# Performance work log

Measured on AMD Instinct MI355X. Metric: run time of the kernel, lower is better.

The kernel has to match this reference:

```python
"""Two-layer hybrid backbone for a flow-matching generator over latent tokens with a context prefix.

Inputs:
  x      (BATCH, SEQ, D_MODEL)      noisy latent tokens on a grid of width GRID_W (row = t // GRID_W, col = t % GRID_W)
  c      (BATCH, D_MODEL)           per-sample conditioning vector (timestep + pooled condition)
  ctx    (BATCH, CTX_LEN, D_MODEL)  un-noised context tokens, processed by the same layer weights
  c_ctx  (D_MODEL,)                 learned constant conditioning vector for context tokens
  plus all layer parameters.
Output:
  (BATCH, SEQ, D_MODEL) latent stream after the final RMSNorm.

Layer pattern: every layer = [half-step SwiGLU] -> [token mixing] -> [half-step SwiGLU], each sub-layer
pre-RMSNorm + adaLN (shift, scale, gate). Even layers mix with a short gated convolution and grouped-query
attention as parallel head groups sharing one input and one output projection; odd layers mix with
multi-head latent attention. Context tokens read only context tokens; latent tokens read context + latent.
"""
import jax
import jax.numpy as jnp
from jax import lax

D_MODEL = 2048
BATCH = 8
SEQ = 2048
DEPTH = 2

GRID_W = 64
CTX_LEN = 256
HEAD_DIM = 128
ROPE_THETA = 10000.0
EPS = 1e-6
Q_BLOCK = 128
N_MOD = 9
D_FF = 5632

CONV_CHANNELS = D_MODEL // 2
GQA_HEADS = (D_MODEL // 2) // HEAD_DIM
GQA_KV_HEADS = 2
GQA_GROUP = GQA_HEADS // GQA_KV_HEADS
HYB_IN = 3 * CONV_CHANNELS + (GQA_HEADS + 2 * GQA_KV_HEADS) * HEAD_DIM
HYB_OUT = CONV_CHANNELS + GQA_HEADS * HEAD_DIM

MLA_HEADS = D_MODEL // HEAD_DIM
MLA_Q_RANK = 768
MLA_KV_RANK = 512
MLA_NOPE = 128
MLA_ROPE = 64
MLA_V = 128
MLA_DOWN = MLA_Q_RANK + MLA_KV_RANK + MLA_ROPE
MLA_SCALE = (MLA_NOPE + MLA_ROPE) ** -0.5

N_EVEN = (DEPTH + 1) // 2
N_ODD = DEPTH // 2


def rms_norm(x, g):
    xf = x.astype(jnp.float32)
    y = xf * lax.rsqrt(jnp.mean(xf * xf, axis=-1, keepdims=True) + EPS)
    return (y * g.astype(jnp.float32)).astype(x.dtype)


def modulated_norm(h, g, shift, scale):
    return rms_norm(h, g) * (1 + scale) + shift


def swiglu(h, w_gate, w_up, w_down):
    return (jax.nn.silu(h @ w_gate) * (h @ w_up)) @ w_down


def axial_rope_tables(n_tok, dim, dtype):
    n_rows = n_tok // GRID_W
    row = jnp.repeat(jnp.arange(n_rows), GRID_W).astype(jnp.float32)
    col = jnp.tile(jnp.arange(GRID_W), n_rows).astype(jnp.float32)
    half = dim // 2
    inv = 1.0 / (ROPE_THETA ** (jnp.arange(0, half, 2, dtype=jnp.float32) / half))
    ang = jnp.concatenate([row[:, None] * inv, col[:, None] * inv], axis=-1)
    return jnp.cos(ang).astype(dtype), jnp.sin(ang).astype(dtype)


def apply_rope(x, cos, sin):
    xp = x.reshape(*x.shape[:-1], x.shape[-1] // 2, 2)
    x0, x1 = xp[..., 0], xp[..., 1]
    return jnp.stack([x0 * cos - x1 * sin, x0 * sin + x1 * cos], axis=-1).reshape(x.shape)


def short_conv3(u, w):
    up = jnp.pad(u, ((0, 0), (1, 1), (0, 0)))
    return up[:, :-2] * w[0] + up[:, 1:-1] * w[1] + up[:, 2:] * w[2]


def sweep_query_blocks(fn, *qs):
    b, t = qs[0].shape[:2]
    nb = t // Q_BLOCK
    blocks = tuple(jnp.moveaxis(q.reshape(b, nb, Q_BLOCK, *q.shape[2:]), 1, 0) for q in qs)
    out = lax.map(lambda qb: fn(*qb), blocks)
    out = jnp.moveaxis(out, 0, 1)
    return out.reshape(b, t, *out.shape[3:])


def gqa_attend(q, k, v):
    s = jnp.einsum('bqgrd,bkgd->bgrqk', q, k).astype(jnp.float32) * (HEAD_DIM ** -0.5)
    p = jax.nn.softmax(s, axis=-1).astype(v.dtype)
    return jnp.einsum('bgrqk,bkgd->bqgrd', p, v)


def mla_attend(qn, qr, kn, kr, v):
    s = (jnp.einsum('bqhd,bkhd->bhqk', qn, kn)
         + jnp.einsum('bqhr,bkr->bhqk', qr, kr)).astype(jnp.float32) * MLA_SCALE
    p = jax.nn.softmax(s, axis=-1).astype(v.dtype)
    return jnp.einsum('bhqk,bkhd->bqhd', p, v)


def conv_attn_mixer(hc, hl, w_in, conv_w, q_norm, k_norm, w_out, cos, sin, need_ctx):
    splits = [CONV_CHANNELS, 2 * CONV_CHANNELS, 3 * CONV_CHANNELS,
              3 * CONV_CHANNELS + GQA_HEADS * HEAD_DIM,
              3 * CONV_CHANNELS + (GQA_HEADS + GQA_KV_HEADS) * HEAD_DIM]

    def project(h):
        b, t = h.shape[:2]
        gate_b, gate_c, u, q, k, v = jnp.split(h @ w_in, splits, axis=-1)
        conv_out = gate_b * short_conv3(gate_c * u, conv_w)
        q = rms_norm(q.reshape(b, t, GQA_KV_HEADS, GQA_GROUP, HEAD_DIM), q_norm)
        k = rms_norm(k.reshape(b, t, GQA_KV_HEADS, HEAD_DIM), k_norm)
        v = v.reshape(b, t, GQA_KV_HEADS, HEAD_DIM)
        return conv_out, q, k, v

    b, t = hl.shape[:2]
    conv_l, ql, kl, vl = project(hl)
    ql = apply_rope(ql, cos[:, None, None], sin[:, None, None])
    kl = apply_rope(kl, cos[:, None], sin[:, None])
    conv_c, qc, kc, vc = project(hc)
    k_all = jnp.concatenate([kc, kl], axis=1)
    v_all = jnp.concatenate([vc, vl], axis=1)
    att_l = sweep_query_blocks(lambda qb: gqa_attend(qb, k_all, v_all), ql)
    out_l = jnp.concatenate([conv_l, att_l.reshape(b, t, -1)], axis=-1) @ w_out
    out_c = None
    if need_ctx:
        att_c = gqa_attend(qc, kc, vc)
        out_c = jnp.concatenate([conv_c, att_c.reshape(hc.shape[0], hc.shape[1], -1)], axis=-1) @ w_out
    return out_c, out_l


def mla_mixer(hc, hl, w_down, q_norm, kv_norm, w_uq, w_ukv, w_o, cos, sin, need_ctx):
    def project(h):
        b, t = h.shape[:2]
        cq, ckv, kr = jnp.split(h @ w_down, [MLA_Q_RANK, MLA_Q_RANK + MLA_KV_RANK], axis=-1)
        q = (rms_norm(cq, q_norm) @ w_uq).reshape(b, t, MLA_HEADS, MLA_NOPE + MLA_ROPE)
        kv = (rms_norm(ckv, kv_norm) @ w_ukv).reshape(b, t, MLA_HEADS, MLA_NOPE + MLA_V)
        qn, qr = jnp.split(q, [MLA_NOPE], axis=-1)
        kn, v = jnp.split(kv, [MLA_NOPE], axis=-1)
        return qn, qr, kn, kr, v

    b, t = hl.shape[:2]
    qnl, qrl, knl, krl, vl = project(hl)
    qrl = apply_rope(qrl, cos[:, None], sin[:, None])
    krl = apply_rope(krl, cos, sin)
    qnc, qrc, knc, krc, vc = project(hc)
    kn_all = jnp.concatenate([knc, knl], axis=1)
    kr_all = jnp.concatenate([krc, krl], axis=1)
    v_all = jnp.concatenate([vc, vl], axis=1)
    att_l = sweep_query_blocks(lambda qn_b, qr_b: mla_attend(qn_b, qr_b, kn_all, kr_all, v_all), qnl, qrl)
    out_l = att_l.reshape(b, t, -1) @ w_o
    out_c = None
    if need_ctx:
        out_c = mla_attend(qnc, qrc, knc, krc, vc).reshape(hc.shape[0], hc.shape[1], -1) @ w_o
    return out_c, out_l


def setup_inputs(seed: int = 0) -> dict:
    key = jax.random.key(seed)
    ks = iter(jax.random.split(key, 32))
    f32 = jnp.float32

    def nrm(shape, fan_in, g=1.0):
        return g * fan_in ** -0.5 * jax.random.normal(next(ks), shape, f32)

    def gain(shape):
        return 1.0 + 0.05 * jax.random.normal(next(ks), shape, f32)

    return {
        'x': jax.random.normal(next(ks), (BATCH, SEQ, D_MODEL), f32),
        'c': jax.random.normal(next(ks), (BATCH, D_MODEL), f32),
        'ctx': jax.random.normal(next(ks), (BATCH, CTX_LEN, D_MODEL), f32),
        'c_ctx': jax.random.normal(next(ks), (D_MODEL,), f32),
        'mod_w': nrm((DEPTH, D_MODEL, N_MOD * D_MODEL), D_MODEL, 0.5),
        'mod_b': 0.02 * jax.random.normal(next(ks), (DEPTH, N_MOD * D_MODEL), f32),
        'norm_ffn1': gain((DEPTH, D_MODEL)),
        'norm_mix': gain((DEPTH, D_MODEL)),
        'norm_ffn2': gain((DEPTH, D_MODEL)),
        'ffn1_w_gate': nrm((DEPTH, D_MODEL, D_FF), D_MODEL),
        'ffn1_w_up': nrm((DEPTH, D_MODEL, D_FF), D_MODEL),
        'ffn1_w_down': nrm((DEPTH, D_FF, D_MODEL), D_FF),
        'ffn2_w_gate': nrm((DEPTH, D_MODEL, D_FF), D_MODEL),
        'ffn2_w_up': nrm((DEPTH, D_MODEL, D_FF), D_MODEL),
        'ffn2_w_down': nrm((DEPTH, D_FF, D_MODEL), D_FF),
        'hyb_w_in': nrm((N_EVEN, D_MODEL, HYB_IN), D_MODEL),
        'hyb_conv_w': nrm((N_EVEN, 3, CONV_CHANNELS), 3),
        'hyb_q_norm': gain((N_EVEN, HEAD_DIM)),
        'hyb_k_norm': gain((N_EVEN, HEAD_DIM)),
        'hyb_w_out': nrm((N_EVEN, HYB_OUT, D_MODEL), HYB_OUT),
        'mla_w_down': nrm((N_ODD, D_MODEL, MLA_DOWN), D_MODEL),
        'mla_q_norm': gain((N_ODD, MLA_Q_RANK)),
        'mla_kv_norm': gain((N_ODD, MLA_KV_RANK)),
        'mla_w_uq': nrm((N_ODD, MLA_Q_RANK, MLA_HEADS * (MLA_NOPE + MLA_ROPE)), MLA_Q_RANK),
        'mla_w_ukv': nrm((N_ODD, MLA_KV_RANK, MLA_HEADS * (MLA_NOPE + MLA_V)), MLA_KV_RANK),
        'mla_w_o': nrm((N_ODD, MLA_HEADS * MLA_V, D_MODEL), MLA_HEADS * MLA_V),
        'final_norm': gain((D_MODEL,)),
    }


def reference(x, c, ctx, c_ctx, mod_w, mod_b, norm_ffn1, norm_mix, norm_ffn2,
              ffn1_w_gate, ffn1_w_up, ffn1_w_down, ffn2_w_gate, ffn2_w_up, ffn2_w_down,
              hyb_w_in, hyb_conv_w, hyb_q_norm, hyb_k_norm, hyb_w_out,
              mla_w_down, mla_q_norm, mla_kv_norm, mla_w_uq, mla_w_ukv, mla_w_o, final_norm):
    n_lat = x.shape[1]
    cos_a, sin_a = axial_rope_tables(n_lat, HEAD_DIM, x.dtype)
    cos_m, sin_m = axial_rope_tables(n_lat, MLA_ROPE, x.dtype)
    silu_c = jax.nn.silu(c)
    silu_cc = jax.nn.silu(c_ctx)
    xl, xc = x, ctx
    for layer in range(DEPTH):
        need_ctx = layer < DEPTH - 1
        m_l = jnp.split((silu_c @ mod_w[layer] + mod_b[layer])[:, None, :], N_MOD, axis=-1)
        m_c = jnp.split(silu_cc @ mod_w[layer] + mod_b[layer], N_MOD, axis=-1)
        f1 = (ffn1_w_gate[layer], ffn1_w_up[layer], ffn1_w_down[layer])
        f2 = (ffn2_w_gate[layer], ffn2_w_up[layer], ffn2_w_down[layer])

        xl = xl + 0.5 * m_l[2] * swiglu(modulated_norm(xl, norm_ffn1[layer], m_l[0], m_l[1]), *f1)
        xc = xc + 0.5 * m_c[2] * swiglu(modulated_norm(xc, norm_ffn1[layer], m_c[0], m_c[1]), *f1)

        hl = modulated_norm(xl, norm_mix[layer], m_l[3], m_l[4])
        hc = modulated_norm(xc, norm_mix[layer], m_c[3], m_c[4])
        i = layer // 2
        if layer % 2 == 0:
            mc, ml = conv_attn_mixer(hc, hl, hyb_w_in[i], hyb_conv_w[i], hyb_q_norm[i], hyb_k_norm[i],
                                     hyb_w_out[i], cos_a, sin_a, need_ctx)
        else:
            mc, ml = mla_mixer(hc, hl, mla_w_down[i], mla_q_norm[i], mla_kv_norm[i], mla_w_uq[i],
                               mla_w_ukv[i], mla_w_o[i], cos_m, sin_m, need_ctx)
        xl = xl + m_l[5] * ml

        xl = xl + 0.5 * m_l[8] * swiglu(modulated_norm(xl, norm_ffn2[layer], m_l[6], m_l[7]), *f2)
        if need_ctx:
            xc = xc + m_c[5] * mc
            xc = xc + 0.5 * m_c[8] * swiglu(modulated_norm(xc, norm_ffn2[layer], m_c[6], m_c[7]), *f2)
    return rms_norm(xl, final_norm)
```

## Files before the change

### kernel.hip

```cpp
#include <hip/hip_runtime.h>
#include <cstdio>
#include <cstdint>
__device__ __forceinline__ int hw_lane() { return (int)__builtin_amdgcn_mbcnt_hi(~0u, __builtin_amdgcn_mbcnt_lo(~0u, 0u)); }
#define FRESH_LANE(l) int l = hw_lane(); asm volatile("" : "+v"(l))
#ifndef XH
#define XH 1
#endif
#if XH
typedef _Float16 xres_t;
#else
typedef float xres_t;
#endif
typedef _Float16 xh4_t __attribute__((ext_vector_type(4)));
typedef float xf4_t __attribute__((ext_vector_type(4)));
__device__ __forceinline__ xf4_t xres_ld4(const xres_t* p) {
#if XH
    return __builtin_convertvector(*(const xh4_t*)p, xf4_t);
#else
    return *(const xf4_t*)p;
#endif
}
__device__ __forceinline__ void xres_st4(xres_t* p, xf4_t v) {
#if XH
    *(xh4_t*)p = __builtin_convertvector(v, xh4_t);
#else
    *(xf4_t*)p = v;
#endif
}
typedef _Float16 xh8_t __attribute__((ext_vector_type(8)));
typedef float xf8_t __attribute__((ext_vector_type(8)));
__device__ __forceinline__ void xres_ld8(const xres_t* p, xf4_t& a, xf4_t& b) {
#if XH
    const xf8_t v = __builtin_convertvector(*(const xh8_t*)p, xf8_t); a = (xf4_t){v[0], v[1], v[2], v[3]}; b = (xf4_t){v[4], v[5], v[6], v[7]};
#else
    a = *(const xf4_t*)p; b = *(const xf4_t*)(p + 4);
#endif
}
__device__ __forceinline__ void xres_st8(xres_t* p, xf4_t a, xf4_t b) {
#if XH
    const xf8_t v = {a[0], a[1], a[2], a[3], b[0], b[1], b[2], b[3]}; *(xh8_t*)p = __builtin_convertvector(v, xh8_t);
#else
    *(xf4_t*)p = a; *(xf4_t*)(p + 4) = b;
#endif
}
#ifndef BATCH_LOCAL
#define BATCH_LOCAL 0
#endif
namespace pg8 {
#define PG8_LAS __attribute__((address_space(3)))
typedef unsigned short bf16_t;
typedef short bf16x8 __attribute__((ext_vector_type(8)));
typedef float f32x4 __attribute__((ext_vector_type(4)));
typedef unsigned u32x4 __attribute__((ext_vector_type(4)));
constexpr int BM = 256, BK = 64, HALF = 128, HTB = HALF * BK * 2  , STAGE_BYTES = 8 * HTB, NXCD = 8, WGM = 8;

__host__ __device__ __forceinline__ int lds_byte(int r, int c) { const int st = (r >> 4) * 2 + (c >> 5), rr = r & 15, cc = c & 31, ob = rr * 64 + cc * 2; return st * 1024 + (ob ^ (((ob >> 9) & 1) << 5)); }
__host__ __device__ __forceinline__ void stage_rc(int b, int& R, int& C) { const int st = b / 1024, sb = b % 1024, swz = sb ^ (((sb >> 9) & 1) << 5); R = (st >> 1) * 16 + swz / 64; C = (st & 1) * 32 + (swz % 64) / 2; }
__host__ __device__ __forceinline__ int perm32(int rho) { const int n = rho >> 4, i = rho & 15; return 8 * (i >> 2) + 4 * n + (i & 3); }

__host__ __device__ __forceinline__ size_t img_off(int row, int col, int K) { return ((size_t)(row >> 7) * (K >> 6) + (col >> 6)) * 16384 + lds_byte(row & 127, col & 63); }
__host__ __device__ __forceinline__ int img_row_perm(int n) { const int p = n & 31; return (n & ~31) + 16 * ((p >> 2) & 1) + 4 * (p >> 3) + (p & 3); }
__host__ __device__ __forceinline__ int img_row_perm_adj(int n) { const int g = (n >> 5) & 7; return (n & ~255) + 128 * (g & 1) + 32 * (g >> 1) + (img_row_perm(n) & 31); }
struct Unit { int pm, pn, k0, kq; };
struct Gemm { const bf16_t* A; const bf16_t* Bt; int lda, ldb, nt; };

struct Sched {
    int nM, nN, nNr, nwg, G, c, mmode, kchunk, wgm, pm0, pn0, bl;
#ifdef PROBE_DOWN
    int probe_alias = 0;
#endif
    __device__ __forceinline__ void init(int nM_, int nNr_, int ksplit, int kchunk_, int mmode_, int G_, int c_, int wgm_ = WGM, int pm0_ = 0, int pn0_ = 0) { nM = nM_; nNr = nNr_; nN = nNr_ * ksplit; nwg = nM * nN; G = G_; c = c_; mmode = mmode_; kchunk = kchunk_; wgm = wgm_; pm0 = pm0_; pn0 = pn0_;
        bl = (BATCH_LOCAL && G_ == 256 && (nM_ & 7) == 0 && pm0_ == 0 && pn0_ == 0) ? 1 : 0; }
    __device__ __forceinline__ bool next(int i, Unit& u) const {
        if (bl) {
            const int x = c & 7, r = c >> 3, nMb = nM >> 3; const int L = i * (G >> 3) + r; if (L >= nMb * nN) return false;
            const int vn = L / nMb, vm = L - vn * nMb, kq = vn / nNr; u.pn = vn - kq * nNr; u.k0 = kq * kchunk; u.kq = kq;
            u.pm = 9 * x + (mmode == 0 ? vm : (mmode == 1 ? 1 + vm : 0)); return true; }
        const long L = (long)i * G + c; if (L >= nwg) return false;
        int wgid = (int)L; { const int q = nwg / NXCD, r = nwg % NXCD, xcd = wgid % NXCD, off = wgid / NXCD; wgid = (xcd < r ? xcd * (q + 1) : r * (q + 1) + (xcd - r) * q) + off; }
        const int nig = wgm * nN, gid = wgid / nig, fm = gid * wgm, gsz = (nM - fm) < wgm ? (nM - fm) : wgm;
        const int vm = fm + ((wgid % nig) % gsz), vn = (wgid % nig) / gsz;
        const int kq = vn / nNr; u.pn = pn0 + vn - kq * nNr; u.k0 = kq * kchunk; u.kq = kq;
        u.pm = (mmode == 0) ? pm0 + vm : ((mmode == 1) ? ((vm >> 3) * 9 + 1 + (vm & 7)) : vm * 9);
#ifdef PROBE_DOWN
        if (probe_alias) u.pm = 1 + (vm & 7);
#endif
        return true;
    }
};

__device__ __forceinline__ unsigned cvt_pk_bf16(float lo, float hi) { unsigned r; asm volatile("v_cvt_pk_bf16_f32 %0, %1, %2" : "=v"(r) : "v"(lo), "v"(hi)); return r; }
__device__ __forceinline__ float silu_f(float g) { return g * __builtin_amdgcn_rcpf(1.0f + __builtin_amdgcn_exp2f(-1.4426950408889634f * g)); }

struct EpiStore {
    static constexpr bool PERM = true, TWICE = false;
    bf16_t* O; int ldc;
    __device__ __forceinline__ void operator()(const f32x4 (&acc)[2][2][4][2], const Unit& u, int wr, int wc, int fr, int fq) const {
        const int row0 = u.pm * BM + wr * 64 + fr, col0 = u.pn * BM + wc * 32 + 8 * fq;
#pragma unroll
        for (int ai = 0; ai < 2; ++ai)
#pragma unroll
            for (int m = 0; m < 4; ++m) { bf16_t* rowp = O + (size_t)(row0 + ai * HALF + m * 16) * ldc + col0;
#pragma unroll
                for (int bj = 0; bj < 2; ++bj) { const f32x4 v0 = acc[ai][bj][m][0], v1 = acc[ai][bj][m][1];
                    u32x4 w; w.x = cvt_pk_bf16(v0[0], v0[1]); w.y = cvt_pk_bf16(v0[2], v0[3]); w.z = cvt_pk_bf16(v1[0], v1[1]); w.w = cvt_pk_bf16(v1[2], v1[3]);
                    *(u32x4*)(rowp + bj * HALF) = w; } }
    }
};
template <bool IMG> struct EpiSwiGLU {
    static constexpr bool PERM = true, TWICE = true;
    bf16_t* O; int ldc;
    __device__ __forceinline__ void operator()(const f32x4 (&acc)[2][2][4][2], const Unit& u, int wr, int wc, int fr, int fq) const {
        const int row0 = u.pm * BM + wr * 64 + fr, col0 = u.pn * HALF + wc * 32 + 8 * fq;
#pragma unroll
        for (int ai = 0; ai < 2; ++ai)
#pragma unroll
            for (int m = 0; m < 4; ++m) { bf16_t* rowp = IMG ? (bf16_t*)((char*)O + img_off(row0 + ai * HALF + m * 16, col0, ldc)) : O + (size_t)(row0 + ai * HALF + m * 16) * ldc + col0;
                const f32x4 g0 = acc[ai][0][m][0], g1 = acc[ai][0][m][1], u0 = acc[ai][1][m][0], u1 = acc[ai][1][m][1];
                u32x4 w;
                w.x = cvt_pk_bf16(silu_f(g0[0]) * u0[0], silu_f(g0[1]) * u0[1]); w.y = cvt_pk_bf16(silu_f(g0[2]) * u0[2], silu_f(g0[3]) * u0[3]);
                w.z = cvt_pk_bf16(silu_f(g1[0]) * u1[0], silu_f(g1[1]) * u1[1]); w.w = cvt_pk_bf16(silu_f(g1[2]) * u1[2], silu_f(g1[3]) * u1[3]);
#ifdef H_NT_STORE
                __builtin_nontemporal_store(w, (u32x4*)rowp); }
#else
                *(u32x4*)rowp = w; }
#endif
    }
};
#ifndef RES_PERM
#define RES_PERM 2
#endif
template <bool HALFC  , bool PART> struct EpiResid {
    static constexpr bool PERM = RES_PERM != 0, TWICE = false;
    xres_t* X; const float* gate; float* P; const float* xin; const float* cin;
    __device__ __forceinline__ void operator()(const f32x4 (&acc)[2][2][4][2], const Unit& u, int wr, int wc, int fr, int fq) const {
        constexpr int NS = PERM ? 4 : 16;
        constexpr int BJS = RES_PERM == 2 ? 32 : HALF;
        const int col0 = u.pn * BM + wc * (RES_PERM == 2 ? 64 : 32) + (PERM ? 8 : 4) * fq;
        const int bq = u.pm / 9, r = (u.pm - bq * 9 == 0) ? 8 : bq;
        const float* gv = gate + (size_t)r * 18432 + col0;
        f32x4 gg[2][2];
#pragma unroll
        for (int bj = 0; bj < 2; ++bj)
#pragma unroll
            for (int n = 0; n < 2; ++n) gg[bj][n] = *(const f32x4*)(gv + bj * BJS + n * NS) * (HALFC ? 0.5f : 1.0f);
        if constexpr (PART) {
            xres_t* base = (xres_t*)P + ((size_t)u.kq * 2048 + (size_t)(bq * BM + wr * 64 + fr)) * 2048 + col0;
#pragma unroll
            for (int ai = 0; ai < 2; ++ai)
#pragma unroll
                for (int m = 0; m < 4; ++m) { xres_t* rowp = base + (size_t)(ai * HALF + m * 16) * 2048;
#pragma unroll
                    for (int bj = 0; bj < 2; ++bj) {
                        if constexpr (PERM) xres_st8(rowp + bj * BJS, acc[ai][bj][m][0] * gg[bj][0], acc[ai][bj][m][1] * gg[bj][1]);
                        else { xres_st4(rowp + bj * BJS, acc[ai][bj][m][0] * gg[bj][0]); xres_st4(rowp + bj * BJS + 16, acc[ai][bj][m][1] * gg[bj][1]); } } }
        } else {
            const int row0 = u.pm * BM + wr * 64 + fr;
            const int tin = u.pm - bq * 9;
            const float* src = xin ? (tin == 0 ? cin + (size_t)(bq * 256 + wr * 64 + fr) * 2048 : xin + (size_t)(bq * 2048 + (tin - 1) * 256 + wr * 64 + fr) * 2048) + col0 : nullptr;
#pragma unroll
            for (int ai = 0; ai < 2; ++ai)
#pragma unroll
                for (int m = 0; m < 4; ++m) { xres_t* rowp = X + (size_t)(row0 + ai * HALF + m * 16) * 2048 + col0;
                    f32x4 xv[2][2];
                    if (src) { const float* srcp = src + (size_t)(ai * HALF + m * 16) * 2048;
#pragma unroll
                        for (int bj = 0; bj < 2; ++bj)
#pragma unroll
                            for (int n = 0; n < 2; ++n) xv[bj][n] = *(const f32x4*)(srcp + bj * BJS + n * NS);
                    } else {
#pragma unroll
                        for (int bj = 0; bj < 2; ++bj) {
                            if constexpr (PERM) xres_ld8(rowp + bj * BJS, xv[bj][0], xv[bj][1]);
                            else { xv[bj][0] = xres_ld4(rowp + bj * BJS); xv[bj][1] = xres_ld4(rowp + bj * BJS + 16); } }
                    }
#pragma unroll
                    for (int bj = 0; bj < 2; ++bj) {
                        if constexpr (PERM) xres_st8(rowp + bj * BJS, xv[bj][0] + acc[ai][bj][m][0] * gg[bj][0], xv[bj][1] + acc[ai][bj][m][1] * gg[bj][1]);
                        else { xres_st4(rowp + bj * BJS, xv[bj][0] + acc[ai][bj][m][0] * gg[bj][0]); xres_st4(rowp + bj * BJS + 16, xv[bj][1] + acc[ai][bj][m][1] * gg[bj][1]); } }
                    if (m & 1) asm volatile("" ::: "memory"); }
        }
    }
};

template <class Epi, bool IMGA = false, bool IMGB = false, bool KREV = false>
__device__ __forceinline__ void gemm_phase(PG8_LAS unsigned char* lds, const Gemm g, const Sched& S, const Epi& E, const int wid  ) {
    FRESH_LANE(lane);
    const int tid = wid * 64 + lane, wr = wid >> 2, wc = wid & 3, fr = lane & 15, fq = lane >> 4;
    const int nt = g.nt;
    unsigned voffA[2], voffB[2];
#pragma unroll
    for (int i = 0; i < 2; ++i) { int R, C; stage_rc(tid * 16 + i * 8192, R, C); const int Rb = Epi::PERM ? ((R & ~31) + perm32(R & 31)) : R;
        voffA[i] = IMGA ? (unsigned)(tid * 16 + i * 8192) : (unsigned)(R * g.lda + C) * 2u; voffB[i] = IMGB ? (unsigned)(tid * 16 + i * 8192) : (unsigned)(Rb * g.ldb + C) * 2u; }
    const size_t kabsA = IMGA ? (size_t)HTB : (size_t)(BK * 2), kabsB = IMGB ? (size_t)HTB : (size_t)(BK * 2);
    const size_t kstepA = KREV ? (size_t)0 - kabsA : kabsA, kstepB = KREV ? (size_t)0 - kabsB : kabsB;
#define PG8_K0A(k0) ((IMGA ? (size_t)((k0) >> 6) * HTB : (size_t)(k0) * 2) + (KREV ? (size_t)(nt - 1) * kabsA : (size_t)0))
#define PG8_K0B(k0) ((IMGB ? (size_t)((k0) >> 6) * HTB : (size_t)(k0) * 2) + (KREV ? (size_t)(nt - 1) * kabsB : (size_t)0))
    const size_t hstepA = (size_t)HALF * g.lda * 2, hstepB = (size_t)HALF * g.ldb * 2;
    const size_t tstepA = 2 * hstepA, tstepB = 2 * hstepB;
    const unsigned ldsw = (unsigned)wid * 1024u;
    const int aoff = lds_byte(wr * 64 + fr, fq * 8), boff = lds_byte(wc * 32 + fr, fq * 8);
#define PG8_SA(b, h) (((b) * 2 + (h)) * HTB)
#define PG8_SB(b, h) ((4 + (b) * 2 + (h)) * HTB)
#ifndef PG8_AUX_A
#define PG8_AUX_A 0
#endif
#ifndef PG8_AUX_B
#define PG8_AUX_B 0
#endif
#define PG8_STAGE(bufoff, gbase, voff) do { _Pragma("unroll") for (int _i = 0; _i < 2; ++_i) { \
        if ((bufoff) < 4 * HTB) __builtin_amdgcn_global_load_lds((const unsigned*)((const char*)(gbase) + (voff)[_i]), (PG8_LAS unsigned*)(lds + (bufoff) + ldsw + _i * 8192), 16, 0, PG8_AUX_A); \
// ... 698 lines not shown
}

__device__ __forceinline__ void xcd_barrier_local(const XcdBarrier& b, bool leader) {
    asm volatile("s_waitcnt vmcnt(0)" ::: "memory");
    __syncthreads();
    if (leader) {
        unsigned* bar = b.bar;
        __builtin_amdgcn_s_waitcnt(0);
        unsigned nloc = b.st[0], nx = b.st[1];
        if (nloc == 0u) { xcd_barrier_complete(bar, b.x, nloc, nx); b.st[0] = nloc; b.st[1] = nx; }
        const unsigned old = xb_add(&bar[XB_XSUB(b.x)], 1u);
        const unsigned gen = old / nloc;
        if (old + 1u == (gen + 1u) * nloc) { xb_add(&bar[XB_XGEN(b.x)], 1u); }
        else XB_SPIN(xb_ld(&bar[XB_XGEN(b.x)]) == gen, bar);
        __builtin_amdgcn_fence(__ATOMIC_ACQUIRE, "agent");
        asm volatile("s_waitcnt vmcnt(0)" ::: "memory");
    }
    __syncthreads();
}
struct Args { const float* in[27]; float* out; unsigned char* ws; int ph_lo, ph_hi; };
struct Frame {
    LAS unsigned char* lds;
    volatile LAS unsigned* MISC;
    int wave, vcu, G;
    unsigned char* ws;
};
__device__ __forceinline__ float wave_sum(float v) {
#pragma unroll
    for (int o = 1; o < 64; o <<= 1) v += __shfl_xor(v, o);
    return v;
}

#ifndef P0_LD16
#define P0_LD16 1
#endif
__device__ __forceinline__ void p0_transpose_item(const float* W, int N, bf16* WT, int dK, int k0, int n0, int drow0, LAS float* scr, int lane, int img  ) {
#if P0_LD16
    f32x4 t_[8];
    const float* wp = W + (size_t)(k0 + (lane >> 3)) * N + n0 + (lane & 7) * 4;
#pragma unroll
    for (int i = 0; i < 8; ++i) t_[i] = *(const f32x4*)(wp + (size_t)(8 * i) * N);
#pragma unroll
    for (int i = 0; i < 8; ++i) { LAS float* d = scr + (8 * i + (lane >> 3)) * 33 + (lane & 7) * 4; d[0] = t_[i].x; d[1] = t_[i].y; d[2] = t_[i].z; d[3] = t_[i].w; }
#else
    float t_[32];
    const float* wp = W + (size_t)(k0 + (lane >> 5)) * N + n0 + (lane & 31);
#pragma unroll
    for (int i = 0; i < 32; ++i) t_[i] = wp[(size_t)(2 * i) * N];
#pragma unroll
    for (int i = 0; i < 32; ++i) scr[(2 * i + (lane >> 5)) * 33 + (lane & 31)] = t_[i];
#endif
    LDS_WAIT(); asm volatile("" ::: "memory");
    const int c = lane & 7;
#pragma unroll
    for (int j = 0; j < 4; ++j) { const int n = (lane >> 3) + 8 * j; const LAS float* s = scr + (8 * c) * 33 + n;
        v4u o; o.x = pk2(s[0 * 33], s[1 * 33]); o.y = pk2(s[2 * 33], s[3 * 33]); o.z = pk2(s[4 * 33], s[5 * 33]); o.w = pk2(s[6 * 33], s[7 * 33]);
        const int dr = drow0 + n;
        if (img == 0) *(v4u*)(WT + (size_t)dr * dK + k0 + 8 * c) = o;
        else *(v4u*)((char*)WT + pg8::img_off(img == 3 ? pg8::img_row_perm_adj(dr) : (img == 2 ? pg8::img_row_perm(dr) : dr), k0 + 8 * c, dK)) = o; }
    LDS_WAIT(); asm volatile("" ::: "memory");
}
#ifndef RES_PERM
#define RES_PERM 2
#endif
static_assert(RES_PERM != 2 || IMG_H, "adjacent column halves need the image-layout weight copies");
#define IMG_RES (RES_PERM == 2 ? (IMG_H ? 48 : 0) : (RES_PERM ? IMG_PERM : IMG_NAT))
struct WDesc { int in_idx, src_off, K, N, mode; unsigned dst_mib2; int items; };
// ... 217 lines not shown
#pragma unroll
    for (int j = 0; j < 8; ++j) A[j] = *(const f32x4*)(gain + NCOL(j, lane));
#if XH && NORM16
    xh8_t vn[4];
#define FN_ISSUE(lr_) do { const xres_t* xr = X + (size_t)(((lr_) >> 11) * SROW + CTXL + ((lr_) & 2047)) * DM + lane * 8; _Pragma("unroll") for (int j = 0; j < 4; ++j) vn[j] = *(const xh8_t*)(xr + j * 512); } while (0)
#define FN_TAKE() do { _Pragma("unroll") for (int j = 0; j < 4; ++j) { const xf8_t t = __builtin_convertvector(vn[j], xf8_t); v[2 * j] = (f32x4){t[0], t[1], t[2], t[3]}; v[2 * j + 1] = (f32x4){t[4], t[5], t[6], t[7]}; } } while (0)
#elif XH
    xh4_t vn[8];
#define FN_ISSUE(lr_) do { const xres_t* xr = X + (size_t)(((lr_) >> 11) * SROW + CTXL + ((lr_) & 2047)) * DM + lane * 4; _Pragma("unroll") for (int j = 0; j < 8; ++j) vn[j] = *(const xh4_t*)(xr + j * 256); } while (0)
#define FN_TAKE() do { _Pragma("unroll") for (int j = 0; j < 8; ++j) v[j] = __builtin_convertvector(vn[j], f32x4); } while (0)
#else
    f32x4 vn[8];
#define FN_ISSUE(lr_) do { const xres_t* xr = X + (size_t)(((lr_) >> 11) * SROW + CTXL + ((lr_) & 2047)) * DM; _Pragma("unroll") for (int j = 0; j < 8; ++j) vn[j] = *(const f32x4*)(xr + NCOL(j, lane)); } while (0)
#define FN_TAKE() do { _Pragma("unroll") for (int j = 0; j < 8; ++j) v[j] = vn[j]; } while (0)
#endif
    if (gw < NB * SEQL) FN_ISSUE(gw);
    for (int lr = gw; lr < NB * SEQL; lr += NGW) {
        f32x4 v[8];
        FN_TAKE();
        const int ln = lr + NGW;
        if (ln < NB * SEQL) FN_ISSUE(ln);
        float ss = 0.f;
#pragma unroll
        for (int j = 0; j < 8; ++j) ss += (v[j].x * v[j].x + v[j].y * v[j].y) + (v[j].z * v[j].z + v[j].w * v[j].w);
        const float rstd = 1.0f / sqrtf(wave_sum(ss) * (1.0f / DM) + EPS);
        float* o = out + (size_t)lr * DM;
#pragma unroll
        for (int j = 0; j < 8; ++j) *(f32x4*)(o + NCOL(j, lane)) = v[j] * rstd * A[j];
    }
#undef FN_ISSUE
#undef FN_TAKE
}

__device__ __forceinline__ void hyb_thin(Frame& F, const float* conv_w, const float* k_gain, const int gw, const int NGW) {
    FRESH_LANE(lane); const int tid = F.wave * 64 + lane; (void)tid;

    bf16* U = (bf16*)(F.ws + WS_H); bf16* AO = (bf16*)(F.ws + WS_AO);
    const float* cosA = (const float*)(F.ws + WS_ROPE); const float* sinA = cosA + SEQL * 64;
    const bool blm = BATCH_LOCAL && F.G == 256 && NGW == 2048;
    for (int n_ = 0; n_ < (MT * 2 + NGW - 1) / NGW; ++n_) {
        const int it = blm ? gw * 18 + n_ : gw + n_ * NGW; if (it >= MT * 2) break;
        const int row = it >> 1, c0 = (it & 1) * 512 + lane * 8, s = row % SROW;
        const bool has_p = (s != 0 && s != CTXL), has_n = (s != CTXL - 1 && s != SROW - 1);
        const bf16* ur = U + (size_t)row * U_LD + c0;
        const v4u zero = (v4u){0u, 0u, 0u, 0u};
        const v4u gb = *(const v4u*)ur, gc1 = *(const v4u*)(ur + 1024), u1 = *(const v4u*)(ur + 2048);
        v4u gc0 = zero, u0 = zero, gc2 = zero, u2 = zero;
        if (has_p) { gc0 = *(const v4u*)(ur - U_LD + 1024); u0 = *(const v4u*)(ur - U_LD + 2048); }
        if (has_n) { gc2 = *(const v4u*)(ur + U_LD + 1024); u2 = *(const v4u*)(ur + U_LD + 2048); }
        float fb[8], fc0[8], fu0[8], fc1[8], fu1[8], fc2[8], fu2[8], y[8];
        unpack8(gb, fb); unpack8(gc0, fc0); unpack8(u0, fu0); unpack8(gc1, fc1); unpack8(u1, fu1); unpack8(gc2, fc2); unpack8(u2, fu2);
        const f32x4 w0a = *(const f32x4*)(conv_w + c0), w0b = *(const f32x4*)(conv_w + c0 + 4);
        const f32x4 w1a = *(const f32x4*)(conv_w + 1024 + c0), w1b = *(const f32x4*)(conv_w + 1024 + c0 + 4);
        const f32x4 w2a = *(const f32x4*)(conv_w + 2048 + c0), w2b = *(const f32x4*)(conv_w + 2048 + c0 + 4);
#pragma unroll
        for (int e = 0; e < 4; ++e) { y[e] = fb[e] * ((fc0[e] * fu0[e]) * w0a[e] + (fc1[e] * fu1[e]) * w1a[e] + (fc2[e] * fu2[e]) * w2a[e]);
            y[4 + e] = fb[4 + e] * ((fc0[4 + e] * fu0[4 + e]) * w0b[e] + (fc1[4 + e] * fu1[4 + e]) * w1b[e] + (fc2[4 + e] * fu2[4 + e]) * w2b[e]); }
        *(v4u*)(AO + (size_t)row * DM + c0) = pack8(y);
    }
    for (int n_ = 0; n_ < 5; ++n_) {
        const int sub = lane >> 4, ch = lane & 15, g = sub & 1;
        int row; bool okr;
        if (blm) { row = gw * 9 + n_ * 2 + (sub >> 1); okr = (n_ * 2 + (sub >> 1)) < 9; }
        else { const int it = gw + n_ * NGW; row = it * 2 + (sub >> 1); okr = it < MT / 2; }
        if (!okr) row = gw * 9;
        const int s = row % SROW;
        bf16* kp = U + (size_t)row * U_LD + 4096 + g * 128 + ch * 8;
        float y[8]; unpack8(*(const v4u*)kp, y);
        float ss = 0.f;
#pragma unroll
        for (int e = 0; e < 8; ++e) ss += y[e] * y[e];
        ss += __shfl_xor(ss, 1); ss += __shfl_xor(ss, 2); ss += __shfl_xor(ss, 4); ss += __shfl_xor(ss, 8);
        const float rstd = 1.0f / sqrtf(ss * (1.0f / 128.0f) + EPS);
        const f32x4 g0 = *(const f32x4*)(k_gain + ch * 8), g1 = *(const f32x4*)(k_gain + ch * 8 + 4);
#pragma unroll
        for (int e = 0; e < 4; ++e) { y[e] = y[e] * rstd * g0[e]; y[4 + e] = y[4 + e] * rstd * g1[e]; }
        if (s >= CTXL) { const int t = s - CTXL; const f32x4 c = *(const f32x4*)(cosA + t * 64 + ch * 4), sn = *(const f32x4*)(sinA + t * 64 + ch * 4);
#pragma unroll
            for (int p = 0; p < 4; ++p) { const float x0 = y[2 * p], x1 = y[2 * p + 1]; y[2 * p] = x0 * c[p] - x1 * sn[p]; y[2 * p + 1] = x0 * sn[p] + x1 * c[p]; } }
        if (okr) *(v4u*)kp = pack8(y);
    }
}

__device__ __forceinline__ void mla_thin(Frame& F, const float* q_gain, const float* kv_gain) {
    FRESH_LANE(lane); const int tid = F.wave * 64 + lane; (void)tid;
    const int gw = F.vcu * NWAVES + F.wave, NGW = F.G * NWAVES;
    bf16* CD = BATCH_LOCAL ? (bf16*)(F.ws + WS_H) + MLA_KVW : (bf16*)(F.ws + WS_CD);
    const float* cosM = (const float*)(F.ws + WS_ROPE) + 2 * SEQL * 64; const float* sinM = cosM + SEQL * 32;
    const bool blm = BATCH_LOCAL && F.G == 256;
    for (int n_ = 0; n_ < (MT + NGW - 1) / NGW; ++n_) {
        const int row = blm ? gw * 9 + n_ : gw + n_ * NGW; if (row >= MT) break;
        bf16* cd = CD + (size_t)row * CD_LD; const int s = row % SROW;
// ... 85 lines not shown
#pragma unroll
                                for (int j = 0; j < 8; ++j) v_[j] = xr[64 * j];
#pragma unroll
                                for (int j = 0; j < 8; ++j) acc_ += v_[j];
                                f32x4* o_ = (f32x4*)(Os + (size_t)lr * (DM / 2)) + ls_;
#pragma unroll
                                for (int j = 0; j < 4; ++j) o_[64 * j] = acc_ * (float)(j + rep_); } }
#endif
                } else
#endif
                {
                pg8::Sched S; S.init(nMv, 2 * DFF / 256, 1, 0, mmode, F.G, bid, GU_WGM);
                pg8::EpiSwiGLU<IMG_H> E{HB, DFF};
                pg8::gemm_phase<pg8::EpiSwiGLU<IMG_H>, IMG_H, IMG_H>(F.lds + RING_OFF, g, S, E, F.wave);
                }
            }
            SEAM();
            if (IN_PH()) {
                const bf16* Wd = (const bf16*)(ws + WS_WD + (size_t)(layer * 2 + f) * SZ_WD);
#ifndef DOWN_WGM
#define DOWN_WGM 8
#endif
                { pg8::Gemm g{HB, Wd, DFF, DFF, DFF / 64};
                  pg8::Sched S; S.init(64, DM / 256, 1, 0, 1, F.G, bid, DOWN_WGM);
                  pg8::EpiResid<true, false> E{X, modL + (f * 6 + 2) * DM, nullptr, (layer == 0 && f == 0) ? args.in[0] : nullptr, args.in[2]};
                  pg8::gemm_phase<pg8::EpiResid<true, false>, IMG_H, IMG_H, DOWN_KREV>(F.lds + RING_OFF, g, S, E, F.wave); }
#ifdef PROBE_DOWN
                { FRESH_LANE(lp_); xcd_barrier(bar, F.wave == 0 && lp_ == 0); }
#if PROBE_DOWN == 2
                { pg8::Gemm g{HB, Wd, DFF, DFF, DFF / 64};
                  pg8::Sched S; S.init(64, DM / 256, 1, 0, 1, F.G, bid);
                  pg8::EpiResid<true, false> E{(xres_t*)(ws + WS_TOTAL + 16 * MiB), modL + (f * 6 + 2) * DM, nullptr, nullptr, nullptr};
                  pg8::gemm_phase<pg8::EpiResid<true, false>, IMG_H, IMG_H>(F.lds + RING_OFF, g, S, E, F.wave); }
#else
                { pg8::Gemm g{HB, Wd, DFF, DFF, DFF / 64};
                  pg8::Sched S; S.init(64, DM / 256, 1, 0, 1, F.G, bid); S.probe_alias = (PROBE_DOWN == 3);
                  pg8::EpiStore E{(bf16*)(ws + WS_END), DM};
                  pg8::gemm_phase<pg8::EpiStore, IMG_H, IMG_H>(F.lds + RING_OFF, g, S, E, F.wave); }
#endif
#endif
                if (!lat_only) {
                  pg8::Gemm g{HB, Wd, DFF, DFF, DFF / 64 / 4};
                  pg8::Sched S; S.init(8, DM / 256, 4, DFF / 4, 2, F.G, bid);
                  pg8::EpiResid<true, true> E{X, modL + (f * 6 + 2) * DM, (float*)(ws + WS_P), nullptr, nullptr};
                  pg8::gemm_phase<pg8::EpiResid<true, true>, IMG_H, IMG_H, DOWN_KREV>(F.lds + RING_OFF, g, S, E, F.wave); }
            }
            SEAM();
            if (f == 0) {
                if (IN_PH()) for (int rep = 0; rep < NREP(4); ++rep) { norm_phase(F, args.in[7] + layer * DM, modL, 3, 4, false, true, nullptr, layer == 0 ? args.in[2] : nullptr); REPBAR(4, rep); }
                SEAM();
                if (layer == 0) {
#if HIN_DEFER
                    if (IN_PH()) for (int rp5 = 0; rp5 < NREP(5); ++rp5) { REPBAR(5, rp5 ^ 1);
                        pg8::Gemm g{XN, (const bf16*)(ws + WS_WHIN), DM, DM, DM / 64};
                        pg8::EpiStore E{HB, U_LD};
                        const int nmain = 72 * 17, nb_ = nmain % F.G, nfill = (nb_ == 0) ? 0 : ((F.G - nb_) < 72 ? (F.G - nb_) : 72);
                        { pg8::Sched S; S.init(72, 17, 1, 0, 0, F.G, bid);
                          pg8::gemm_phase<pg8::EpiStore, IMG_H, IMG_H>(F.lds + RING_OFF, g, S, E, F.wave); }
                        if (nfill > 0 && bid >= nb_) { pg8::Sched S; S.init(nfill, 1, 1, 0, 0, nfill, bid - nb_, pg8::WGM, 0, 17);
                          pg8::gemm_phase<pg8::EpiStore, IMG_H, IMG_H>(F.lds + RING_OFF, g, S, E, F.wave); }
                    }
                    SEAM();
                    if (IN_PH()) {
                        const int nmain = 72 * 17, nb_ = nmain % F.G, nfill = (nb_ == 0) ? 0 : ((F.G - nb_) < 72 ? (F.G - nb_) : 72), nrest = 72 - nfill;
                        const int ngemm = nrest < F.G / 2 ? nrest : 0;
                        if (bid < ngemm) { pg8::Gemm g{XN, (const bf16*)(ws + WS_WHIN), DM, DM, DM / 64}; pg8::EpiStore E{HB, U_LD};
// ... 132 lines not shown
```

Before: 6.381 ms.

## Route epilogue stores through buffer stores and disable 16-byte transpose loads

GEMM epilogue stores (plain store, SwiGLU, residual and partial-sum) now use raw buffer stores with a compile-time cache-policy bit, which defaults to off. The P0 transpose loader switches from 16-byte loads to the older path by default. A sliding-window version of the conv step and a null-epilogue probe are also added, both behind flags that are off by default. The buffer-store path mainly changes address arithmetic (32-bit offsets in place of 64-bit pointers) and risks overflow if an offset exceeds 32 bits.

```diff
diff --git a/kernel.hip b/kernel.hip
--- a/kernel.hip
+++ b/kernel.hip
@@ -43,6 +43,22 @@
     *(xf4_t*)p = a; *(xf4_t*)(p + 4) = b;
 #endif
 }
+#ifndef WT_X
+#define WT_X 0
+#endif
+#ifndef WT_H
+#define WT_H 0
+#endif
+#ifndef WT_O
+#define WT_O 0
+#endif
+typedef unsigned wt_v4u __attribute__((ext_vector_type(4)));
+__device__ __forceinline__ __amdgpu_buffer_rsrc_t wt_rsrc(const void* base, size_t bytes) { return __builtin_amdgcn_make_buffer_rsrc((void*)base, (short)0, (int)bytes, 0x00020000); }
+template <int WT> __device__ __forceinline__ void wt_store16(__amdgpu_buffer_rsrc_t r, unsigned byte_off, wt_v4u v) { __builtin_amdgcn_raw_buffer_store_b128(v, r, (int)byte_off, 0, WT ? 16 : 0); }
+#if XH
+__device__ __forceinline__ void xres_st8_wt(__amdgpu_buffer_rsrc_t r, unsigned elem_off, xf4_t a, xf4_t b) {
+    const xf8_t v = {a[0], a[1], a[2], a[3], b[0], b[1], b[2], b[3]}; const xh8_t h = __builtin_convertvector(v, xh8_t); wt_store16<WT_X>(r, elem_off * 2u, __builtin_bit_cast(wt_v4u, h)); }
+#endif
 #ifndef BATCH_LOCAL
 #define BATCH_LOCAL 0
 #endif
@@ -97,34 +113,47 @@
     bf16_t* O; int ldc;
     __device__ __forceinline__ void operator()(const f32x4 (&acc)[2][2][4][2], const Unit& u, int wr, int wc, int fr, int fq) const {
         const int row0 = u.pm * BM + wr * 64 + fr, col0 = u.pn * BM + wc * 32 + 8 * fq;
+        const __amdgpu_buffer_rsrc_t rs = wt_rsrc(O, (size_t)18432 * ldc * 2);
 #pragma unroll
         for (int ai = 0; ai < 2; ++ai)
 #pragma unroll
-            for (int m = 0; m < 4; ++m) { bf16_t* rowp = O + (size_t)(row0 + ai * HALF + m * 16) * ldc + col0;
+            for (int m = 0; m < 4; ++m) { const unsigned ro = (unsigned)((row0 + ai * HALF + m * 16) * ldc + col0) * 2u;
 #pragma unroll
                 for (int bj = 0; bj < 2; ++bj) { const f32x4 v0 = acc[ai][bj][m][0], v1 = acc[ai][bj][m][1];
                     u32x4 w; w.x = cvt_pk_bf16(v0[0], v0[1]); w.y = cvt_pk_bf16(v0[2], v0[3]); w.z = cvt_pk_bf16(v1[0], v1[1]); w.w = cvt_pk_bf16(v1[2], v1[3]);
-                    *(u32x4*)(rowp + bj * HALF) = w; } }
+                    wt_store16<WT_O>(rs, ro + bj * HALF * 2, w); } }
     }
 };
+#ifdef PROBE_DOWN
+struct EpiNull {
+    static constexpr bool PERM = true, TWICE = false;
+    __device__ __forceinline__ void operator()(const f32x4 (&acc)[2][2][4][2], const Unit& u, int wr, int wc, int fr, int fq) const {
+#pragma unroll
+        for (int ai = 0; ai < 2; ++ai)
+#pragma unroll
+            for (int bj = 0; bj < 2; ++bj)
+#pragma unroll
+                for (int m = 0; m < 4; ++m)
+#pragma unroll
+                    for (int n = 0; n < 2; ++n) asm volatile("" :: "v"(acc[ai][bj][m][n]));
+    }
+};
+#endif
 template <bool IMG> struct EpiSwiGLU {
     static constexpr bool PERM = true, TWICE = true;
     bf16_t* O; int ldc;
     __device__ __forceinline__ void operator()(const f32x4 (&acc)[2][2][4][2], const Unit& u, int wr, int wc, int fr, int fq) const {
         const int row0 = u.pm * BM + wr * 64 + fr, col0 = u.pn * HALF + wc * 32 + 8 * fq;
+        const __amdgpu_buffer_rsrc_t rs = wt_rsrc(O, (size_t)18432 * ldc * 2);
 #pragma unroll
         for (int ai = 0; ai < 2; ++ai)
 #pragma unroll
-            for (int m = 0; m < 4; ++m) { bf16_t* rowp = IMG ? (bf16_t*)((char*)O + img_off(row0 + ai * HALF + m * 16, col0, ldc)) : O + (size_t)(row0 + ai * HALF + m * 16) * ldc + col0;
+            for (int m = 0; m < 4; ++m) { const unsigned ro = IMG ? (unsigned)img_off(row0 + ai * HALF + m * 16, col0, ldc) : (unsigned)((row0 + ai * HALF + m * 16) * ldc + col0) * 2u;
                 const f32x4 g0 = acc[ai][0][m][0], g1 = acc[ai][0][m][1], u0 = acc[ai][1][m][0], u1 = acc[ai][1][m][1];
                 u32x4 w;
                 w.x = cvt_pk_bf16(silu_f(g0[0]) * u0[0], silu_f(g0[1]) * u0[1]); w.y = cvt_pk_bf16(silu_f(g0[2]) * u0[2], silu_f(g0[3]) * u0[3]);
                 w.z = cvt_pk_bf16(silu_f(g1[0]) * u1[0], silu_f(g1[1]) * u1[1]); w.w = cvt_pk_bf16(silu_f(g1[2]) * u1[2], silu_f(g1[3]) * u1[3]);
-#ifdef H_NT_STORE
-                __builtin_nontemporal_store(w, (u32x4*)rowp); }
-#else
-                *(u32x4*)rowp = w; }
-#endif
+                wt_store16<WT_H>(rs, ro, w); }
     }
 };
 #ifndef RES_PERM
@@ -146,16 +175,26 @@
             for (int n = 0; n < 2; ++n) gg[bj][n] = *(const f32x4*)(gv + bj * BJS + n * NS) * (HALFC ? 0.5f : 1.0f);
         if constexpr (PART) {
             xres_t* base = (xres_t*)P + ((size_t)u.kq * 2048 + (size_t)(bq * BM + wr * 64 + fr)) * 2048 + col0;
+#if XH
+            const __amdgpu_buffer_rsrc_t rs = wt_rsrc(P, (size_t)4 * 2048 * 2048 * 2);
+#endif
 #pragma unroll
             for (int ai = 0; ai < 2; ++ai)
 #pragma unroll
                 for (int m = 0; m < 4; ++m) { xres_t* rowp = base + (size_t)(ai * HALF + m * 16) * 2048;
 #pragma unroll
                     for (int bj = 0; bj < 2; ++bj) {
+#if XH
+                        if constexpr (PERM) xres_st8_wt(rs, (unsigned)(rowp + bj * BJS - (xres_t*)P), acc[ai][bj][m][0] * gg[bj][0], acc[ai][bj][m][1] * gg[bj][1]);
+#else
                         if constexpr (PERM) xres_st8(rowp + bj * BJS, acc[ai][bj][m][0] * gg[bj][0], acc[ai][bj][m][1] * gg[bj][1]);
+#endif
                         else { xres_st4(rowp + bj * BJS, acc[ai][bj][m][0] * gg[bj][0]); xres_st4(rowp + bj * BJS + 16, acc[ai][bj][m][1] * gg[bj][1]); } } }
         } else {
             const int row0 = u.pm * BM + wr * 64 + fr;
+#if XH
+            const __amdgpu_buffer_rsrc_t rsx = wt_rsrc(X, (size_t)18432 * 2048 * 2);
+#endif
             const int tin = u.pm - bq * 9;
             const float* src = xin ? (tin == 0 ? cin + (size_t)(bq * 256 + wr * 64 + fr) * 2048 : xin + (size_t)(bq * 2048 + (tin - 1) * 256 + wr * 64 + fr) * 2048) + col0 : nullptr;
 #pragma unroll
@@ -176,7 +215,11 @@
                     }
 #pragma unroll
                     for (int bj = 0; bj < 2; ++bj) {
+#if XH
+                        if constexpr (PERM) xres_st8_wt(rsx, (unsigned)(rowp + bj * BJS - X), xv[bj][0] + acc[ai][bj][m][0] * gg[bj][0], xv[bj][1] + acc[ai][bj][m][1] * gg[bj][1]);
+#else
                         if constexpr (PERM) xres_st8(rowp + bj * BJS, xv[bj][0] + acc[ai][bj][m][0] * gg[bj][0], xv[bj][1] + acc[ai][bj][m][1] * gg[bj][1]);
+#endif
                         else { xres_st4(rowp + bj * BJS, xv[bj][0] + acc[ai][bj][m][0] * gg[bj][0]); xres_st4(rowp + bj * BJS + 16, xv[bj][1] + acc[ai][bj][m][1] * gg[bj][1]); } }
                     if (m & 1) asm volatile("" ::: "memory"); }
         }
@@ -941,7 +984,7 @@
 }
 
 #ifndef P0_LD16
-#define P0_LD16 1
+#define P0_LD16 0
 #endif
 __device__ __forceinline__ void p0_transpose_item(const float* W, int N, bf16* WT, int dK, int k0, int n0, int drow0, LAS float* scr, int lane, int img  ) {
 #if P0_LD16
@@ -1225,12 +1268,44 @@
 #undef FN_TAKE
 }
 
+#ifndef HYB_SLIDE
+#define HYB_SLIDE 0
+#endif
 __device__ __forceinline__ void hyb_thin(Frame& F, const float* conv_w, const float* k_gain, const int gw, const int NGW) {
     FRESH_LANE(lane); const int tid = F.wave * 64 + lane; (void)tid;
 
     bf16* U = (bf16*)(F.ws + WS_H); bf16* AO = (bf16*)(F.ws + WS_AO);
     const float* cosA = (const float*)(F.ws + WS_ROPE); const float* sinA = cosA + SEQL * 64;
     const bool blm = BATCH_LOCAL && F.G == 256 && NGW == 2048;
+#if HYB_SLIDE
+    { const v4u zero = (v4u){0u, 0u, 0u, 0u};
+      for (int wi = gw; wi < (MT / 9) * 2; wi += NGW) {
+        const int blk = wi >> 1, hf = wi & 1, r0 = blk * 9, c0 = hf * 512 + lane * 8;
+        const f32x4 w0a = *(const f32x4*)(conv_w + c0), w0b = *(const f32x4*)(conv_w + c0 + 4);
+        const f32x4 w1a = *(const f32x4*)(conv_w + 1024 + c0), w1b = *(const f32x4*)(conv_w + 1024 + c0 + 4);
+        const f32x4 w2a = *(const f32x4*)(conv_w + 2048 + c0), w2b = *(const f32x4*)(conv_w + 2048 + c0 + 4);
+        const bf16* ub = U + (size_t)r0 * U_LD + c0;
+        v4u gP = zero, uP = zero;
+        if (r0 > 0) { gP = *(const v4u*)(ub - U_LD + 1024); uP = *(const v4u*)(ub - U_LD + 2048); }
+        v4u gC = *(const v4u*)(ub + 1024), uC = *(const v4u*)(ub + 2048), bC = *(const v4u*)ub;
+        v4u gN = *(const v4u*)(ub + U_LD + 1024), uN = *(const v4u*)(ub + U_LD + 2048), bN = *(const v4u*)(ub + U_LD);
+#pragma unroll
+        for (int i = 0; i < 9; ++i) {
+            const int row = r0 + i, s = row % SROW;
+            v4u gNN = zero, uNN = zero, bNN = zero;
+            if (i + 2 < 10 && row + 2 < MT) { const bf16* un = ub + (size_t)(i + 2) * U_LD; gNN = *(const v4u*)(un + 1024); uNN = *(const v4u*)(un + 2048); if (i + 2 < 9) bNN = *(const v4u*)un; }
+            const bool has_p = (s != 0 && s != CTXL), has_n = (s != CTXL - 1 && s != SROW - 1);
+            float fb[8], fc0[8], fu0[8], fc1[8], fu1[8], fc2[8], fu2[8], y[8];
+            unpack8(bC, fb); unpack8(has_p ? gP : zero, fc0); unpack8(has_p ? uP : zero, fu0); unpack8(gC, fc1); unpack8(uC, fu1); unpack8(has_n ? gN : zero, fc2); unpack8(has_n ? uN : zero, fu2);
+#pragma unroll
+            for (int e = 0; e < 4; ++e) { y[e] = fb[e] * ((fc0[e] * fu0[e]) * w0a[e] + (fc1[e] * fu1[e]) * w1a[e] + (fc2[e] * fu2[e]) * w2a[e]);
+                y[4 + e] = fb[4 + e] * ((fc0[4 + e] * fu0[4 + e]) * w0b[e] + (fc1[4 + e] * fu1[4 + e]) * w1b[e] + (fc2[4 + e] * fu2[4 + e]) * w2b[e]); }
+            *(v4u*)(AO + (size_t)row * DM + c0) = pack8(y);
+            gP = gC; uP = uC; gC = gN; uC = uN; bC = bN; gN = gNN; uN = uNN; bN = bNN;
+        }
+      }
+    }
+#else
     for (int n_ = 0; n_ < (MT * 2 + NGW - 1) / NGW; ++n_) {
         const int it = blm ? gw * 18 + n_ : gw + n_ * NGW; if (it >= MT * 2) break;
         const int row = it >> 1, c0 = (it & 1) * 512 + lane * 8, s = row % SROW;
@@ -1251,6 +1326,7 @@
             y[4 + e] = fb[4 + e] * ((fc0[4 + e] * fu0[4 + e]) * w0b[e] + (fc1[4 + e] * fu1[4 + e]) * w1b[e] + (fc2[4 + e] * fu2[4 + e]) * w2b[e]); }
         *(v4u*)(AO + (size_t)row * DM + c0) = pack8(y);
     }
+#endif
     for (int n_ = 0; n_ < 5; ++n_) {
         const int sub = lane >> 4, ch = lane & 15, g = sub & 1;
         int row; bool okr;
@@ -1402,6 +1478,11 @@
                   pg8::Sched S; S.init(64, DM / 256, 1, 0, 1, F.G, bid);
                   pg8::EpiResid<true, false> E{(xres_t*)(ws + WS_TOTAL + 16 * MiB), modL + (f * 6 + 2) * DM, nullptr, nullptr, nullptr};
                   pg8::gemm_phase<pg8::EpiResid<true, false>, IMG_H, IMG_H>(F.lds + RING_OFF, g, S, E, F.wave); }
+#elif PROBE_DOWN == 4
+                { pg8::Gemm g{HB, Wd, DFF, DFF, DFF / 64};
+                  pg8::Sched S; S.init(64, DM / 256, 1, 0, 1, F.G, bid);
+                  pg8::EpiNull E{};
+                  pg8::gemm_phase<pg8::EpiNull, IMG_H, IMG_H>(F.lds + RING_OFF, g, S, E, F.wave); }
 #else
                 { pg8::Gemm g{HB, Wd, DFF, DFF, DFF / 64};
                   pg8::Sched S; S.init(64, DM / 256, 1, 0, 1, F.G, bid); S.probe_alias = (PROBE_DOWN == 3);
```

After: 6.364 ms. Within noise of the previous version (-0.3%).
